# Performance work log

Measured on AMD Instinct MI355X. Metric: run time of the kernel, lower is better.

Reference implementation:

```python
import math
import jax, jax.numpy as jnp
from jax import lax

D_MODEL = 1024
BATCH = 4
SEQ = 8192
DEPTH = 2

GRID_W = 64
CTX_LEN = 256
N_BRANCH = 4
BRANCH_WIDTH = 256
POOL_WIDTH = 256
POOL_GROUPS = 4
POOL_GROUP_DIM = POOL_WIDTH // POOL_GROUPS
POOL_WINDOWS = (2, 4, 8, 16)
NA_HEADS = 4
NA_HEAD_DIM = 64
NA_WIDTH = NA_HEADS * NA_HEAD_DIM
NA_ROWS = 8
NA_COLS = 16
DIFF_HEADS = 4
DIFF_HEAD_DIM = 32
DIFF_QK_WIDTH = DIFF_HEADS * 2 * DIFF_HEAD_DIM
DIFF_V_WIDTH = DIFF_HEADS * 2 * DIFF_HEAD_DIM
MLA_HEADS = 4
MLA_NOPE_DIM = 64
MLA_ROPE_DIM = 32
MLA_V_DIM = 64
MLA_Q_RANK = 256
MLA_KV_RANK = 128
FFN_HIDDEN = 2816
N_ADA = 9
ROPE_BASE = 10000.0
Q_BLOCK = 128
NORM_EPS = 1e-6
NEG_INF = -1e30
MIX_SPLITS = (POOL_WIDTH, NA_WIDTH, NA_WIDTH, NA_WIDTH, DIFF_QK_WIDTH, DIFF_QK_WIDTH, DIFF_V_WIDTH, MLA_Q_RANK, MLA_KV_RANK, MLA_ROPE_DIM, N_BRANCH * D_MODEL)
MIX_IN_WIDTH = sum(MIX_SPLITS)


def rmsnorm(x, g):
    xf = x.astype(jnp.float32)
    y = xf * lax.rsqrt(jnp.mean(xf * xf, axis=-1, keepdims=True) + NORM_EPS)
    return (y * g.astype(jnp.float32)).astype(x.dtype)


def modulate(xn, shift, scale):
    return xn * (1 + scale) + shift


def swiglu(x, w_in, w_out):
    a, b = jnp.split(x @ w_in, 2, axis=-1)
    return (jax.nn.silu(a) * b) @ w_out


def split_heads(t, h):
    b, n, _ = t.shape
    return t.reshape(b, n, h, -1).transpose(0, 2, 1, 3)


def merge_heads(t):
    b, h, n, d = t.shape
    return t.transpose(0, 2, 1, 3).reshape(b, n, h * d)


def split_mix(proj):
    points, acc = [], 0
    for w in MIX_SPLITS[:-1]:
        acc += w
        points.append(acc)
    return jnp.split(proj, points, axis=-1)


def rope_tables(n, rot_dim):
    t = jnp.arange(n, dtype=jnp.int32)
    pos = jnp.stack([t // GRID_W, t % GRID_W], axis=0).astype(jnp.float32)
    half = rot_dim // 2
    inv = ROPE_BASE ** (-jnp.arange(0, half, 2, dtype=jnp.float32) / half)
    ang = pos[:, :, None] * inv
    return jnp.cos(ang), jnp.sin(ang)


def apply_axial_rope(x, cos, sin):
    half = x.shape[-1] // 2
    quarter = half // 2
    outs = []
    for a in range(2):
        xa = x[..., a * half:(a + 1) * half].astype(jnp.float32)
        x1, x2 = xa[..., :quarter], xa[..., quarter:]
        outs.append(x1 * cos[a] - x2 * sin[a])
        outs.append(x1 * sin[a] + x2 * cos[a])
    return jnp.concatenate(outs, axis=-1).astype(x.dtype)


def sweep_query_blocks(fn, q, axis):
    n = q.shape[axis]
    nb = n // Q_BLOCK
    qb = q.reshape(q.shape[:axis] + (nb, Q_BLOCK) + q.shape[axis + 1:])
    qb = jnp.moveaxis(qb, axis, 0)
    out = lax.map(fn, qb)
    out = jnp.moveaxis(out, 0, 2)
    return out.reshape(out.shape[:2] + (n, out.shape[-1]))


def softmax_attend(q, k, v, scale):
    s = jnp.einsum('bhqd,bhkd->bhqk', q, k).astype(jnp.float32) * scale
    p = jax.nn.softmax(s, axis=-1).astype(v.dtype)
    return jnp.einsum('bhqk,bhkd->bhqd', p, v)


def centred_mean_minus_self(u, w):
    n = u.shape[1]
    cs = jnp.cumsum(u.astype(jnp.float32), axis=1)
    cs = jnp.pad(cs, ((0, 0), (1, 0), (0, 0)))
    i = jnp.arange(n)
    lo = jnp.clip(i - w // 2, 0, n)
    hi = jnp.clip(i - w // 2 + w, 0, n)
    cnt = (hi - lo).astype(jnp.float32)
    mean = (cs[:, hi] - cs[:, lo]) / cnt[None, :, None]
    return mean.astype(u.dtype) - u


def pool_mixer(u, w_grp, scale):
    b, n, _ = u.shape
    ug = u.reshape(b, n, POOL_GROUPS, POOL_GROUP_DIM)
    pooled = jnp.stack([centred_mean_minus_self(ug[:, :, g], w) for g, w in enumerate(POOL_WINDOWS)], axis=2)
    y = jnp.einsum('bngc,gce->bnge', pooled, w_grp).reshape(b, n, POOL_WIDTH)
    return y * scale


def neighbourhood_attention(q, k, v, kc, vc, rpb):
    b, h, n, dh = q.shape
    rows = n // GRID_W
    kr = min(NA_ROWS, rows)
    scale = dh ** -0.5
    r = jnp.arange(rows)
    key_rows = jnp.clip(r - kr // 2, 0, rows - kr)[:, None] + jnp.arange(kr)[None, :]
    j = jnp.arange(GRID_W)
    col_start = jnp.clip(j - NA_COLS // 2, 0, GRID_W - NA_COLS)
    col_ok = (j[None, :] >= col_start[:, None]) & (j[None, :] < col_start[:, None] + NA_COLS)
    dr = key_rows - r[:, None]
    dc = jnp.clip(j[None, :] - j[:, None] + NA_COLS - 1, 0, 2 * NA_COLS - 2)
    bias = jnp.take(rpb[:, dr + NA_ROWS - 1], dc, axis=-1).astype(jnp.float32)
    bias = jnp.where(col_ok, bias, NEG_INF).transpose(0, 1, 3, 2, 4)
    qg = q.reshape(b, h, rows, GRID_W, dh)
    kg = k.reshape(b, h, rows, GRID_W, dh)[:, :, key_rows]
    vg = v.reshape(b, h, rows, GRID_W, dh)[:, :, key_rows]
    s_loc = jnp.einsum('bhrqd,bhrikd->bhrqik', qg, kg).astype(jnp.float32) * scale + bias[None]
    s_ctx = jnp.einsum('bhrqd,bhld->bhrql', qg, kc).astype(jnp.float32) * scale
    n_loc = kr * GRID_W
    s = jnp.concatenate([s_loc.reshape(b, h, rows, GRID_W, n_loc), s_ctx], axis=-1)
    p = jax.nn.softmax(s, axis=-1).astype(v.dtype)
    p_loc = p[..., :n_loc].reshape(b, h, rows, GRID_W, kr, GRID_W)
    out = jnp.einsum('bhrqik,bhrikd->bhrqd', p_loc, vg) + jnp.einsum('bhrql,bhld->bhrqd', p[..., n_loc:], vc)
    return out.reshape(b, h, n, dh)


def diff_heads(t):
    b, n, _ = t.shape
    return t.reshape(b, n, DIFF_HEADS, 2, DIFF_HEAD_DIM).transpose(0, 2, 3, 1, 4)


def diff_attend(q, k, v, lam):
    s = jnp.einsum('bhcqd,bhckd->bhcqk', q, k).astype(jnp.float32) * DIFF_HEAD_DIM ** -0.5
    p = jax.nn.softmax(s, axis=-1)
    w = (p[:, :, 0] - lam * p[:, :, 1]).astype(v.dtype)
    return jnp.einsum('bhqk,bhke->bhqe', w, v)


def mla_project(qa, kva, kr, lp, rope):
    q = split_heads(rmsnorm(qa, lp['mla_q_norm_g']) @ lp['mla_w_qb'], MLA_HEADS)
    kv = split_heads(rmsnorm(kva, lp['mla_kv_norm_g']) @ lp['mla_w_kvb'], MLA_HEADS)
    q_nope, q_rope = q[..., :MLA_NOPE_DIM], q[..., MLA_NOPE_DIM:]
    k_nope, v = kv[..., :MLA_NOPE_DIM], kv[..., MLA_NOPE_DIM:]
    kr = kr[:, None]
    if rope is not None:
        q_rope = apply_axial_rope(q_rope, *rope)
        kr = apply_axial_rope(kr, *rope)
    q = jnp.concatenate([q_nope, q_rope], axis=-1)
    k = jnp.concatenate([k_nope, jnp.broadcast_to(kr, k_nope.shape[:-1] + (MLA_ROPE_DIM,))], axis=-1)
    return q, k, v


def merge_branches(ys, gate, w_branch, w_out):
    b, n, _ = gate.shape
    g = jax.nn.sigmoid(gate).reshape(b, n, N_BRANCH, D_MODEL)
    merged = g[:, :, 0] * (ys[0] @ w_branch[0])
    for i in range(1, N_BRANCH):
        merged = merged + g[:, :, i] * (ys[i] @ w_branch[i])
    return merged @ w_out


def token_mixing(u, uc, lp, lam_init, rope_diff, rope_mla, ctx_out):
    (a_pool, a_nq, a_nk, a_nv, a_dq, a_dk, a_dv, a_mq, a_mkv, a_mkr, a_gate) = split_mix(u @ lp['mix_w_in'])
    (c_pool, c_nq, c_nk, c_nv, c_dq, c_dk, c_dv, c_mq, c_mkv, c_mkr, c_gate) = split_mix(uc @ lp['mix_w_in'])
    y_pool = pool_mixer(a_pool, lp['pool_w'], lp['pool_scale'])
    nk_c, nv_c = split_heads(c_nk, NA_HEADS), split_heads(c_nv, NA_HEADS)
    y_na = merge_heads(neighbourhood_attention(split_heads(a_nq, NA_HEADS), split_heads(a_nk, NA_HEADS), split_heads(a_nv, NA_HEADS), nk_c, nv_c, lp['na_rpb']))
    dl = lp['diff_lambda'].astype(jnp.float32)
    lam = jnp.exp(jnp.sum(dl[0] * dl[1])) - jnp.exp(jnp.sum(dl[2] * dl[3])) + lam_init
    dq = apply_axial_rope(diff_heads(a_dq), *rope_diff)
    dk = apply_axial_rope(diff_heads(a_dk), *rope_diff)
    dv = split_heads(a_dv, DIFF_HEADS)
    dq_c, dk_c, dv_c = diff_heads(c_dq), diff_heads(c_dk), split_heads(c_dv, DIFF_HEADS)
    dk_all = jnp.concatenate([dk, dk_c], axis=3)
    dv_all = jnp.concatenate([dv, dv_c], axis=2)
    d_out = sweep_query_blocks(lambda qb: diff_attend(qb, dk_all, dv_all, lam), dq, axis=3)
    def diff_post(o):
        return merge_heads(rmsnorm(o, lp['diff_subln_g']) * (1.0 - lam_init))
    y_diff = diff_post(d_out)
    mla_scale = (MLA_NOPE_DIM + MLA_ROPE_DIM) ** -0.5
    mq, mk, mv = mla_project(a_mq, a_mkv, a_mkr, lp, rope_mla)
    mq_c, mk_c, mv_c = mla_project(c_mq, c_mkv, c_mkr, lp, None)
    mk_all = jnp.concatenate([mk, mk_c], axis=2)
    mv_all = jnp.concatenate([mv, mv_c], axis=2)
    y_mla = merge_heads(sweep_query_blocks(lambda qb: softmax_attend(qb, mk_all, mv_all, mla_scale), mq, axis=2))
    y = merge_branches([y_pool, y_na, y_diff, y_mla], a_gate, lp['branch_w_out'], lp['mix_w_out'])
    if not ctx_out:
        return y, None
    yc_pool = pool_mixer(c_pool, lp['pool_w'], lp['pool_scale'])
    yc_na = merge_heads(softmax_attend(split_heads(c_nq, NA_HEADS), nk_c, nv_c, NA_HEAD_DIM ** -0.5))
    yc_diff = diff_post(diff_attend(dq_c, dk_c, dv_c, lam))
    yc_mla = merge_heads(softmax_attend(mq_c, mk_c, mv_c, mla_scale))
    yc = merge_branches([yc_pool, yc_na, yc_diff, yc_mla], c_gate, lp['branch_w_out'], lp['mix_w_out'])
    return y, yc


def trunk_layer(h, hc, ada_lat, ada_ctx, lp, lam_init, rope_diff, rope_mla, ctx_out):
    m = jnp.split(ada_lat[:, None, :], N_ADA, axis=-1)
    mc = jnp.split(ada_ctx[None, :], N_ADA, axis=-1)

    def ffn_update(t, mod, sub, ffn_idx):
        tn = modulate(rmsnorm(t, lp['norm_g'][sub]), mod[3 * sub], mod[3 * sub + 1])
        return t + 0.5 * mod[3 * sub + 2] * swiglu(tn, lp['ffn_w_in'][ffn_idx], lp['ffn_w_out'][ffn_idx])

    h = ffn_update(h, m, 0, 0)
    hc = ffn_update(hc, mc, 0, 0)
    u = modulate(rmsnorm(h, lp['norm_g'][1]), m[3], m[4])
    uc = modulate(rmsnorm(hc, lp['norm_g'][1]), mc[3], mc[4])
    y, yc = token_mixing(u, uc, lp, lam_init, rope_diff, rope_mla, ctx_out)
    h = h + m[5] * y
    h = ffn_update(h, m, 2, 1)
    if ctx_out:
        hc = hc + mc[5] * yc
        hc = ffn_update(hc, mc, 2, 1)
    return h, hc


def setup_inputs(seed: int = 0) -> dict:
    key = jax.random.key(seed)
# ... rest of the reference not shown
```

## Files before the change

### kernel.hip

```cpp
#include <hip/hip_runtime.h>
#include <hip/hip_cooperative_groups.h>
#include <cstdio>
namespace cg = cooperative_groups;

#define LAS __attribute__((address_space(3)))
typedef unsigned short bf16_t;
typedef short bf16x8 __attribute__((ext_vector_type(8)));
typedef short s16x4 __attribute__((ext_vector_type(4)));
typedef float f32x4 __attribute__((ext_vector_type(4)));
typedef float f32x16 __attribute__((ext_vector_type(16)));
typedef unsigned u32x4 __attribute__((ext_vector_type(4)));
typedef unsigned u32x2 __attribute__((ext_vector_type(2)));

#ifndef PROBE_MASK
#define PROBE_MASK 0
#endif
#ifndef N_LAUNCH_MODE
#define N_LAUNCH_MODE 1
#endif

constexpr int RL = 32768, RA = 33792, FH = 2816;
constexpr int PJW = 2304;
constexpr int C_NQ = 256, C_NK = 512, C_NV = 768, C_DQ = 1024, C_DK = 1280, C_DV = 1536, C_MQ = 1792, C_MKV = 2048, C_MKR = 2176;
constexpr float LOG2E = 1.4426950408889634f;
constexpr float NEPS = 1e-6f;
constexpr int XCD_BAR_WORDS_C = 3456;

constexpr size_t SZ_W1 = 2ull * 5632 * 1024 * 2, SZ_W2 = 2ull * 1024 * 2816 * 2, SZ_WM = 6400ull * 1024 * 2, SZ_WL = 1024ull * 384 * 2, SZ_WB = 4ull * 1024 * 256 * 2, SZ_WO = 1024ull * 1024 * 2;
constexpr size_t OFF_W1 = 0, OFF_W2 = OFF_W1 + SZ_W1, OFF_WM = OFF_W2 + SZ_W2, OFF_WL = OFF_WM + SZ_WM, OFF_WB = OFF_WL + SZ_WL, OFF_WO = OFF_WB + SZ_WB;
constexpr size_t OFF_HC = OFF_WO + SZ_WO;
constexpr size_t OFF_MOD = OFF_HC + 1024ull * 1024 * 4;
constexpr size_t OFF_ROPE = OFF_MOD + 2ull * 5 * 9216 * 4;
constexpr size_t OFF_RSTD = OFF_ROPE + 128 * 8 * 8;
constexpr size_t OFF_A = OFF_RSTD + (size_t)RA * 2 * 4;
constexpr size_t OFF_B = OFF_A + (size_t)RA * 1024 * 2;
constexpr size_t OFF_C = OFF_B + (size_t)RA * PJW * 2;
constexpr size_t OFF_D = OFF_C + (size_t)RA * 4096;
constexpr size_t OFF_MK = OFF_D + (size_t)RA * 384 * 2, OFF_MV = OFF_MK + (size_t)RA * 384 * 2;
constexpr size_t OFF_BAR = OFF_D + (size_t)RA * 1024 * 2;
constexpr size_t WS_END = OFF_BAR + XCD_BAR_WORDS_C * 4;

struct Params {
    const float *x, *c, *ctx, *c_ctx, *ada_w, *ada_b, *norm_g, *ffn_w_in, *ffn_w_out, *mix_w_in, *pool_w, *pool_scale, *na_rpb, *diff_lambda, *diff_subln_g,
        *mla_q_norm_g, *mla_kv_norm_g, *mla_w_qb, *mla_w_kvb, *branch_w_out, *mix_w_out, *final_norm_g;
    float* out; unsigned char* ws;
    int ph_lo, ph_hi;
};

typedef const __attribute__((address_space(4))) Params* PK;

typedef float f32x2_ __attribute__((ext_vector_type(2)));
typedef __bf16 bf16x2_ __attribute__((ext_vector_type(2)));
__device__ __forceinline__ unsigned cvt_pk_bf16(float lo, float hi) { const f32x2_ v = {lo, hi}; return __builtin_bit_cast(unsigned, __builtin_convertvector(v, bf16x2_)); }
__device__ __forceinline__ float bf_lo(unsigned u) { return __uint_as_float(u << 16); }
__device__ __forceinline__ float bf_hi(unsigned u) { return __uint_as_float(u & 0xffff0000u); }
__device__ __forceinline__ float fast_exp2(float x) { return __builtin_amdgcn_exp2f(x); }
__device__ __forceinline__ float fast_rcp(float x) { return __builtin_amdgcn_rcpf(x); }
__device__ __forceinline__ float sigmoidf_(float x) { return fast_rcp(1.0f + fast_exp2(-x * LOG2E)); }
__device__ __forceinline__ float shflx(float v, int m) {
    int lane = __builtin_amdgcn_mbcnt_hi(~0u, __builtin_amdgcn_mbcnt_lo(~0u, 0)); asm volatile("" : "+v"(lane));
    return __int_as_float(__builtin_amdgcn_ds_bpermute((lane ^ m) << 2, __float_as_int(v)));
}
__device__ __forceinline__ float wave_sum(float v) {
    v += shflx(v, 32); v += shflx(v, 16); v += shflx(v, 8); v += shflx(v, 4); v += shflx(v, 2); v += shflx(v, 1); return v;
}
__device__ __forceinline__ int opaque_tid() { int t = threadIdx.x; asm volatile("" : "+v"(t)); return t; }
__device__ __forceinline__ int opaque_bid() { int t = blockIdx.x; asm volatile("" : "+s"(t)); return t; }
__device__ __forceinline__ int opaque_gdim() { int t = gridDim.x; asm volatile("" : "+s"(t)); return t; }
__device__ __forceinline__ int clampi(int v, int lo, int hi) { return v < lo ? lo : (v > hi ? hi : v); }

#define XB_TMO      128
#define XB_XCNT(j)  (256  + 64 * (j))
#define XB_XSUB(j)  (1280 + 64 * (j))
#define XB_XGEN(j)  (2304 + 64 * (j))
#define XB_TOP      3328
#define XB_TOPGEN   3392
#define XCD_BAR_WORDS 3456
#define XB_SPIN_CAP (1u << 20)
__device__ __forceinline__ unsigned xb_ld(unsigned* p)              { return __hip_atomic_load(p, __ATOMIC_RELAXED, __HIP_MEMORY_SCOPE_AGENT); }
__device__ __forceinline__ unsigned xb_add(unsigned* p, unsigned v) { return __hip_atomic_fetch_add(p, v, __ATOMIC_RELAXED, __HIP_MEMORY_SCOPE_AGENT); }
__device__ __forceinline__ unsigned xb_xcc_id() { return (unsigned)__builtin_amdgcn_s_getreg((3 << 11) | 20) & 0xFu; }
#define XB_SPIN(cond, bar) do { unsigned _sp = 0; while (cond) { __builtin_amdgcn_s_sleep(1); \
    if ((++_sp & 255u) == 0u) { if (xb_ld(&(bar)[XB_TMO])) break; if (_sp > XB_SPIN_CAP) { atomicAdd(&(bar)[XB_TMO], 1u); break; } } } } while (0)
__device__ __forceinline__ void xcd_barrier_post(unsigned* bar) { if (opaque_tid() == 0) (void)xb_add(&bar[XB_XCNT(xb_xcc_id())], 1u); }
__device__ __forceinline__ void xcd_barrier_complete(unsigned* bar, unsigned x, unsigned& nloc, unsigned& nx) {
    const unsigned G = gridDim.x;
    unsigned sum, cnt, mine, sp = 0u;
    for (;;) {
        sum = 0u; cnt = 0u; mine = 0u;
#pragma unroll
        for (unsigned j = 0; j < 16; ++j) { const unsigned c = xb_ld(&bar[XB_XCNT(j)]); sum += c; cnt += (c > 0u) ? 1u : 0u; mine = (j == x) ? c : mine; }
        if (sum == G) break;
        __builtin_amdgcn_s_sleep(1);
        if ((++sp & 255u) == 0u) { if (xb_ld(&bar[XB_TMO])) break; if (sp > XB_SPIN_CAP) { atomicAdd(&bar[XB_TMO], 1u); break; } }
    }
    nloc = mine > 0u ? mine : 1u; nx = cnt > 0u ? cnt : 1u;
}
__device__ __forceinline__ void xcd_barrier(unsigned* bar, volatile LAS unsigned* st) {
    asm volatile("s_waitcnt vmcnt(0)" ::: "memory");
    __syncthreads();
    if (opaque_tid() == 0) {
        const unsigned x = xb_xcc_id();
        __builtin_amdgcn_s_waitcnt(0);
        unsigned nloc = st[0], nx = st[1];
        if (nloc == 0u) { xcd_barrier_complete(bar, x, nloc, nx); st[0] = nloc; st[1] = nx; }
        const unsigned old = xb_add(&bar[XB_XSUB(x)], 1u);
        const unsigned gen = old / nloc;
        if (old + 1u == (gen + 1u) * nloc) {
            __builtin_amdgcn_fence(__ATOMIC_RELEASE, "agent");
            asm volatile("s_waitcnt vmcnt(0)" ::: "memory");
            const unsigned og = xb_add(&bar[XB_TOP], 1u);
            const unsigned tg = og / nx;
            if (og + 1u == (tg + 1u) * nx) xb_add(&bar[XB_TOPGEN], 1u);
            else XB_SPIN(xb_ld(&bar[XB_TOPGEN]) == tg, bar);
            __builtin_amdgcn_fence(__ATOMIC_ACQUIRE, "agent");
            xb_add(&bar[XB_XGEN(x)], 1u);
            asm volatile("s_waitcnt vmcnt(0)" ::: "memory");
        } else {
            XB_SPIN(xb_ld(&bar[XB_XGEN(x)]) == gen, bar);
            __builtin_amdgcn_fence(__ATOMIC_ACQUIRE, "agent");
            asm volatile("s_waitcnt vmcnt(0)" ::: "memory");
        }
    }
    __syncthreads();
}

namespace pg8 {
constexpr int BM = 256, BK = 64, HALF = 128, HTB = HALF * BK * 2, STAGE_BYTES = 8 * HTB, NXCD = 8, WGM = 8;
__device__ __forceinline__ int lds_byte(int r, int c) { const int st = (r >> 4) * 2 + (c >> 5), rr = r & 15, cc = c & 31, ob = rr * 64 + cc * 2; return st * 1024 + (ob ^ (((ob >> 9) & 1) << 5)); }
__device__ __forceinline__ void stage_rc(int b, int& R, int& C) { const int st = b / 1024, sb = b % 1024, swz = sb ^ (((sb >> 9) & 1) << 5); R = (st >> 1) * 16 + swz / 64; C = (st & 1) * 32 + (swz % 64) / 2; }
__device__ __forceinline__ int perm32(int rho) { const int n = rho >> 4, i = rho & 15; return 8 * (i >> 2) + 4 * n + (i & 3); }
struct Unit { int pm, pn; };
struct Gemm { const bf16_t* A; const bf16_t* Bt; int M, N, K, lda, ldb; };
struct StaticOrder {
    int nM, nN, nwg, G, c;
    __device__ void init(int M, int N, int G_, int c_) { nM = M / BM; nN = N / BM; nwg = nM * nN; G = G_; c = c_; }
    __device__ bool next(int i, Unit& u) const {
        const long L = (long)i * G + c; if (L >= nwg) return false;
        int wgid = (int)L; { const int q = nwg / NXCD, r = nwg % NXCD, xcd = wgid % NXCD, off = wgid / NXCD; wgid = (xcd < r ? xcd * (q + 1) : r * (q + 1) + (xcd - r) * q) + off; }
        const int nig = WGM * nN, gid = wgid / nig, fm = gid * WGM, gsz = (nM - fm) < WGM ? (nM - fm) : WGM;
        u.pm = fm + ((wgid % nig) % gsz); u.pn = (wgid % nig) / gsz; return true;
    }
};

template <class Epi>
__device__ __forceinline__ void gemm_phase(LAS unsigned char* lds, const Gemm g, const StaticOrder& S, const Epi& E) {
    const int tid = opaque_tid(), wid = __builtin_amdgcn_readfirstlane(tid >> 6), lane = tid & 63, wr = wid >> 2, wc = wid & 3, fr = lane & 15, fq = lane >> 4;
    const int K = g.K, nt = K / BK;
    unsigned voffA[2], voffB[2];
#pragma unroll
    for (int i = 0; i < 2; ++i) { int R, C; stage_rc(tid * 16 + i * 8192, R, C); const int Rb = Epi::PERM ? ((R & ~31) + perm32(R & 31)) : R;
        voffA[i] = (unsigned)(R * g.lda + C) * 2u; voffB[i] = (unsigned)(Rb * g.ldb + C) * 2u; }
    const size_t kstep = (size_t)(BK * 2);
    const size_t hstepA = (size_t)HALF * g.lda * 2, hstepB = (size_t)HALF * g.ldb * 2;
    const size_t tstepA = 2 * hstepA, tstepB = 2 * hstepB;
    const unsigned ldsw = (unsigned)wid * 1024u;
    const int aoff = lds_byte(wr * 64 + fr, fq * 8), boff = lds_byte(wc * 32 + fr, fq * 8);
#define PG8_SA(b, h) (((b) * 2 + (h)) * HTB)
#define PG8_SB(b, h) ((4 + (b) * 2 + (h)) * HTB)
#define PG8_STAGE(bufoff, gbase, voff) do { _Pragma("unroll") for (int _i = 0; _i < 2; ++_i) \
        __builtin_amdgcn_global_load_lds((const unsigned*)((const char*)(gbase) + (voff)[_i]), (LAS unsigned*)(lds + (bufoff) + ldsw + _i * 8192), 16, 0, 0); } while (0)
#define PG8_LDA(dst, b, h) do { _Pragma("unroll") for (int m = 0; m < 4; ++m) _Pragma("unroll") for (int k = 0; k < 2; ++k) dst[m][k] = *(const LAS bf16x8*)(lds + PG8_SA(b, h) + aoff + m * 2048 + k * 1024); } while (0)
#define PG8_LDB(dst, b, h) do { _Pragma("unroll") for (int n = 0; n < 2; ++n) _Pragma("unroll") for (int k = 0; k < 2; ++k) dst[n][k] = *(const LAS bf16x8*)(lds + PG8_SB(b, h) + boff + n * 2048 + k * 1024); } while (0)
#define PG8_MMA(ai, bj, At, Bt) do { __builtin_amdgcn_s_setprio(1); _Pragma("unroll") for (int m = 0; m < 4; ++m) _Pragma("unroll") for (int n = 0; n < 2; ++n) _Pragma("unroll") for (int k = 0; k < 2; ++k) \
        acc[ai][bj][m][n] = __builtin_amdgcn_mfma_f32_16x16x32_bf16(Bt[n][k], At[m][k], acc[ai][bj][m][n], 0, 0, 0); __builtin_amdgcn_s_setprio(0); } while (0)
#define PG8_WAIT_V(n) asm volatile("s_waitcnt vmcnt(" #n ")" ::: "memory")
#define PG8_WAIT_L(n) asm volatile("s_waitcnt lgkmcnt(" #n ")" ::: "memory")
#define PG8_BAR __builtin_amdgcn_s_barrier()
#define PG8_SCHED __builtin_amdgcn_sched_barrier(0)
    Unit cur, nxt; int ui = 0;
    if (!S.next(0, cur)) return;
    f32x4 acc[2][2][4][2];
#pragma unroll
    for (int a = 0; a < 2; ++a)
#pragma unroll
        for (int b = 0; b < 2; ++b)
#pragma unroll
            for (int m = 0; m < 4; ++m)
#pragma unroll
                for (int n = 0; n < 2; ++n) acc[a][b][m][n] = (f32x4){0.f, 0.f, 0.f, 0.f};
    bf16x8 At[4][2], B0[2][2], B1[2][2];
    const char* cA = (const char*)g.A + (size_t)cur.pm * tstepA; const char* cB = (const char*)g.Bt + (size_t)cur.pn * tstepB;
    PG8_STAGE(PG8_SB(0, 0), cB, voffB); PG8_STAGE(PG8_SA(0, 0), cA, voffA); PG8_STAGE(PG8_SB(0, 1), cB + hstepB, voffB); PG8_STAGE(PG8_SA(0, 1), cA + hstepA, voffA);
    if (wr == 1) PG8_BAR;
    PG8_WAIT_V(4); PG8_BAR;
    PG8_STAGE(PG8_SB(1, 0), cB + kstep, voffB); PG8_STAGE(PG8_SA(1, 0), cA + kstep, voffA); PG8_STAGE(PG8_SB(1, 1), cB + hstepB + kstep, voffB);
    PG8_WAIT_V(6); PG8_BAR;
    for (;;) {
        const bool has_next = S.next(ui + 1, nxt);
        const char* nA = has_next ? (const char*)g.A + (size_t)nxt.pm * tstepA : cA; const char* nB = has_next ? (const char*)g.Bt + (size_t)nxt.pn * tstepB : cB;
        for (int t = 0; t < nt; t += 2) {
            const bool last = (t == nt - 2);
            const char* a1 = cA + (size_t)(t + 1) * kstep;
            const char* a2 = last ? nA : cA + (size_t)(t + 2) * kstep; const char* b2 = last ? nB : cB + (size_t)(t + 2) * kstep;
            const char* a3 = a2 + kstep; const char* b3 = b2 + kstep;
            PG8_LDB(B0, 0, 0); PG8_SCHED; PG8_LDA(At, 0, 0); PG8_STAGE(PG8_SA(1, 1), a1 + hstepA, voffA);
            PG8_WAIT_L(8); PG8_BAR; PG8_WAIT_L(0); PG8_MMA(0, 0, At, B0); PG8_BAR; PG8_SCHED;
            PG8_LDB(B1, 0, 1); PG8_STAGE(PG8_SB(0, 0), b2, voffB);
            PG8_BAR; PG8_WAIT_L(0); PG8_MMA(0, 1, At, B1); PG8_BAR;
// ... 34 lines not shown
#undef PG8_MMA
#undef PG8_WAIT_V
#undef PG8_WAIT_L
#undef PG8_BAR
#undef PG8_SCHED
}
}
using pg8::Unit;

__device__ __forceinline__ size_t g8_off(int row, int colg) { return ((size_t)(row >> 4) * 128 + (colg >> 5)) * 512 + (row & 15) * 32 + (colg & 31); }

struct EpiSwiglu {
    static constexpr bool HOOK = false;
    static constexpr bool PERM = true;
    bf16_t* HID;
    __device__ __forceinline__ void operator()(const f32x4 (&acc)[2][2][4][2], const Unit& u, int wr, int wc, int fr, int fq) const {
        const int row0 = u.pm * 256 + wr * 64 + fr, col0 = u.pn * 128 + wc * 32 + 8 * fq;
#pragma unroll
        for (int ai = 0; ai < 2; ++ai)
#pragma unroll
            for (int m = 0; m < 4; ++m) {
                const int row = row0 + ai * 128 + m * 16;
                float hv[8];
#pragma unroll
                for (int n = 0; n < 2; ++n)
#pragma unroll
                    for (int j = 0; j < 4; ++j) { const float a = acc[ai][0][m][n][j], b = acc[ai][1][m][n][j]; hv[4 * n + j] = a * sigmoidf_(a) * b; }
                u32x4 w; w.x = cvt_pk_bf16(hv[0], hv[1]); w.y = cvt_pk_bf16(hv[2], hv[3]); w.z = cvt_pk_bf16(hv[4], hv[5]); w.w = cvt_pk_bf16(hv[6], hv[7]);
                *(u32x4*)(HID + (size_t)row * FH + col0) = w;
            }
    }
};
struct EpiResid {
    static constexpr bool HOOK = false;
    static constexpr bool PERM = false;
    float* Hl; float* Hc; const float* gate; float coef;
    __device__ __forceinline__ void operator()(const f32x4 (&acc)[2][2][4][2], const Unit& u, int wr, int wc, int fr, int fq) const {
        const int row0 = u.pm * 256 + wr * 64 + fr, col0 = u.pn * 256 + wc * 32 + 4 * fq;
#pragma unroll
        for (int ai = 0; ai < 2; ++ai)
#pragma unroll
            for (int m = 0; m < 4; ++m) {
                const int row = row0 + ai * 128 + m * 16;
                float* hp = row < RL ? Hl + (size_t)row * 1024 : Hc + (size_t)(row - RL) * 1024;
                const float* gp = gate + (row < RL ? (row >> 13) : 4) * 9216;
#pragma unroll
                for (int bj = 0; bj < 2; ++bj)
#pragma unroll
                    for (int n = 0; n < 2; ++n) {
                        const int c = col0 + bj * 128 + n * 16;
                        const f32x4 g4 = *(const f32x4*)(gp + c); f32x4 h4 = *(const f32x4*)(hp + c);
                        h4 += (g4 * coef) * acc[ai][bj][m][n];
                        *(f32x4*)(hp + c) = h4;
                    }
            }
    }
};
struct EpiPJ {
    static constexpr bool HOOK = false;
    static constexpr bool PERM = true;
    bf16_t* PJ; unsigned char* G8;
    __device__ __forceinline__ void operator()(const f32x4 (&acc)[2][2][4][2], const Unit& u, int wr, int wc, int fr, int fq) const {
        const int row0 = u.pm * 256 + wr * 64 + fr, c0 = wc * 32 + 8 * fq;
        if (u.pn < 9) {
#pragma unroll
            for (int ai = 0; ai < 2; ++ai)
#pragma unroll
                for (int m = 0; m < 4; ++m) {
                    const int row = row0 + ai * 128 + m * 16;
#pragma unroll
                    for (int bj = 0; bj < 2; ++bj) {
                        const f32x4 v0 = acc[ai][bj][m][0], v1 = acc[ai][bj][m][1];
                        u32x4 w; w.x = cvt_pk_bf16(v0[0], v0[1]); w.y = cvt_pk_bf16(v0[2], v0[3]); w.z = cvt_pk_bf16(v1[0], v1[1]); w.w = cvt_pk_bf16(v1[2], v1[3]);
                        *(u32x4*)(PJ + (size_t)row * PJW + u.pn * 256 + bj * 128 + c0) = w;
                    }
                }
        } else {
#pragma unroll
            for (int ai = 0; ai < 2; ++ai)
#pragma unroll
                for (int m = 0; m < 4; ++m) {
                    const int row = row0 + ai * 128 + m * 16;
#pragma unroll
                    for (int bj = 0; bj < 2; ++bj) {
                        unsigned q[8];
#pragma unroll
                        for (int n = 0; n < 2; ++n)
#pragma unroll
                            for (int j = 0; j < 4; ++j) { int v = (int)(sigmoidf_(acc[ai][bj][m][n][j]) * 256.0f); q[4 * n + j] = (unsigned)(v > 255 ? 255 : v); }
                        u32x2 w; w.x = q[0] | (q[1] << 8) | (q[2] << 16) | (q[3] << 24); w.y = q[4] | (q[5] << 8) | (q[6] << 16) | (q[7] << 24);
                        *(u32x2*)(G8 + g8_off(row, (u.pn - 9) * 256 + bj * 128 + c0)) = w;
                    }
                }
        }
    }
};
struct EpiMLA {
    static constexpr bool HOOK = false;
    static constexpr bool PERM = true;
    bf16_t *MQ, *MK, *MV; const float* RSTD; const float2* RT;
    __device__ __forceinline__ void operator()(const f32x4 (&acc)[2][2][4][2], const Unit& u, int wr, int wc, int fr, int fq) const {
        const int row0 = u.pm * 256 + wr * 64 + fr;
#pragma unroll
        for (int bj = 0; bj < 2; ++bj) {
            const int cg0 = u.pn * 256 + bj * 128 + wc * 32;
            if (cg0 >= 896) continue;
// ... 109 lines not shown
            wt_rows64(dst, 1024, [&](int nl, int k) { const int np = j * 64 + nl, pn = np >> 8, wi = np & 255; const int col = wi < 128 ? pn * 128 + wi : FH + pn * 128 + (wi - 128); return src[(size_t)k * 5632 + col]; });
        } else if (it < 208) {
            const int q = it - 176, f = q / 16, j = q % 16; const float* src = p->ffn_w_out + ((size_t)(l * 2 + f) * FH) * 1024;
            bf16_t* dst = (bf16_t*)(ws + OFF_W2) + ((size_t)f * 1024 + j * 64) * FH;
            wt_rows64(dst, FH, [&](int nl, int k) { return src[(size_t)k * 1024 + j * 64 + nl]; });
        } else if (it < 308) {
            const int j = it - 208; const float* src = p->mix_w_in + (size_t)l * 1024 * 6304;
            bf16_t* dst = (bf16_t*)(ws + OFF_WM) + (size_t)j * 64 * 1024;
            wt_rows64(dst, 1024, [&](int nl, int k) { const int np = j * 64 + nl; const int col = np < 2208 ? np : (np < 2304 ? -1 : np - 96); return col < 0 ? 0.f : src[(size_t)k * 6304 + col]; });
        } else if (it < 324) {
            const int j = it - 308; const float* src = p->mix_w_out + (size_t)l * 1024 * 1024;
            bf16_t* dst = (bf16_t*)(ws + OFF_WO) + (size_t)j * 64 * 1024;
            wt_rows64(dst, 1024, [&](int nl, int k) { return src[(size_t)k * 1024 + j * 64 + nl]; });
        } else if (it < 372) {
            const int q = it - 324, bi = 1 + q / 16, j = q % 16; const float* src = p->branch_w_out + ((size_t)(l * 4 + bi) * 256) * 1024;
            bf16_t* dst = (bf16_t*)(ws + OFF_WB) + (size_t)j * 64 * 1024 + bi * 256;
            wt_rows64(dst, 256, [&](int nl, int k) { return src[(size_t)k * 1024 + j * 64 + nl]; }, 1024);
        } else if (it < 388) {
            const int j = it - 372; const float* wb = p->branch_w_out + ((size_t)(l * 4) * 256) * 1024; const float* pw = p->pool_w + (size_t)l * 4 * 64 * 64; const float* ps = p->pool_scale + l * 256;
            bf16_t* dst = (bf16_t*)(ws + OFF_WB) + (size_t)j * 64 * 1024;
            wt_rows64(dst, 256, [&](int nl, int k) { const int gI = k >> 6, n = j * 64 + nl; const float* pr = pw + (size_t)k * 64; float s = 0.f;
                for (int e = 0; e < 64; ++e) s += pr[e] * ps[gI * 64 + e] * wb[(size_t)(gI * 64 + e) * 1024 + n]; return s; }, 1024);
        } else if (it < 404) {
            const int j = it - 388; const float* wq = p->mla_w_qb + (size_t)l * 256 * 384; const float* wk = p->mla_w_kvb + (size_t)l * 128 * 512;
            const float* gq = p->mla_q_norm_g + l * 256; const float* gk = p->mla_kv_norm_g + l * 128;
            bf16_t* dst = (bf16_t*)(ws + OFF_WL) + (size_t)j * 64 * 384;
            wt_rows64(dst, 384, [&](int nl, int k) { const int n = j * 64 + nl;
                if (n < 384) return k < 256 ? gq[k] * wq[(size_t)k * 384 + n] : 0.f;
                if (n < 896) return k >= 256 ? gk[k - 256] * wk[(size_t)(k - 256) * 512 + (n - 384)] : 0.f;
                return 0.f; });
        } else if (it < 404 + 288) {
            const int q = it - 404, ll = q / 144, cb = q % 144;
            LAS float* sc = (LAS float*)lds;
            LAS float* red = (LAS float*)(lds + 5 * 1024 * 4);
            __syncthreads();
            for (int i = opaque_tid(); i < 5 * 1024; i += 512) { const int r = i >> 10, k = i & 1023; const float cv = r < 4 ? p->c[r * 1024 + k] : p->c_ctx[k]; sc[i] = cv * sigmoidf_(cv); }
            __syncthreads();
            const int jl = opaque_tid() & 63, kg = opaque_tid() >> 6; const int col = cb * 64 + jl;
            const float* wsrc = p->ada_w + (size_t)ll * 1024 * 9216 + col;
            float a0 = 0.f, a1 = 0.f, a2 = 0.f, a3 = 0.f, a4 = 0.f;
            for (int k = kg * 128; k < kg * 128 + 128; ++k) { const float wv = wsrc[(size_t)k * 9216]; a0 += sc[k] * wv; a1 += sc[1024 + k] * wv; a2 += sc[2048 + k] * wv; a3 += sc[3072 + k] * wv; a4 += sc[4096 + k] * wv; }
            red[(kg * 5 + 0) * 64 + jl] = a0; red[(kg * 5 + 1) * 64 + jl] = a1; red[(kg * 5 + 2) * 64 + jl] = a2; red[(kg * 5 + 3) * 64 + jl] = a3; red[(kg * 5 + 4) * 64 + jl] = a4;
            __syncthreads();
            if (opaque_tid() < 320) { const int r = opaque_tid() >> 6; float s = p->ada_b[ll * 9216 + col];
                for (int q2 = 0; q2 < 8; ++q2) s += red[(q2 * 5 + r) * 64 + jl];
                ((float*)(ws + OFF_MOD))[(size_t)(ll * 5 + r) * 9216 + col] = s; }
        } else {
            for (int i = opaque_tid(); i < 1024; i += 512) { const int pos = i >> 3, fi = i & 7; const float inv = exp2f(-(float)fi * 0.125f * 13.287712379549449f); const float ang = (float)pos * inv;
                ((float2*)(ws + OFF_ROPE))[i] = make_float2(cosf(ang), sinf(ang)); }
        }
    }
}

__device__ void norm_mod_phase(const float* srcL, const float* srcC, float* cpyL, float* cpyC, const float* g, const float* mod, bf16_t* TN, int nrows) {
    const int tid_ = opaque_tid(); const int lane = tid_ & 63, gw = opaque_bid() * 8 + (tid_ >> 6), nw = opaque_gdim() * 8;
    for (int row = gw; row < nrows; row += nw) {
        const bool lat = row < RL;
        const float* sp = lat ? srcL + (size_t)row * 1024 : srcC + (size_t)(row - RL) * 1024;
        const float* mp = mod + (lat ? (row >> 13) : 4) * 9216;
        f32x4 v[4]; float ss = 0.f;
#pragma unroll
        for (int j = 0; j < 4; ++j) { v[j] = *(const f32x4*)(sp + 256 * j + 4 * lane); ss += v[j][0] * v[j][0] + v[j][1] * v[j][1] + v[j][2] * v[j][2] + v[j][3] * v[j][3]; }
        if (cpyL) { float* cp = lat ? cpyL + (size_t)row * 1024 : cpyC + (size_t)(row - RL) * 1024;
#pragma unroll
            for (int j = 0; j < 4; ++j) *(f32x4*)(cp + 256 * j + 4 * lane) = v[j]; }
        ss = wave_sum(ss);
        const float rstd = rsqrtf(ss * (1.0f / 1024.0f) + NEPS);
#pragma unroll
        for (int j = 0; j < 4; ++j) {
            const int col = 256 * j + 4 * lane;
            const f32x4 gg = *(const f32x4*)(g + col), sh = *(const f32x4*)(mp + col), sc = *(const f32x4*)(mp + 1024 + col);
            float o[4];
#pragma unroll
            for (int e = 0; e < 4; ++e) o[e] = (v[j][e] * rstd * gg[e]) * (1.0f + sc[e]) + sh[e];
            u32x2 w; w.x = cvt_pk_bf16(o[0], o[1]); w.y = cvt_pk_bf16(o[2], o[3]);
            *(u32x2*)(TN + (size_t)row * 1024 + col) = w;
        }
    }
}
__device__ void final_norm_phase(float* H, const float* g) {
    const int tid_ = opaque_tid(); const int lane = tid_ & 63, gw = opaque_bid() * 8 + (tid_ >> 6), nw = opaque_gdim() * 8;
    for (int row = gw; row < RL; row += nw) {
        float* sp = H + (size_t)row * 1024; f32x4 v[4]; float ss = 0.f;
#pragma unroll
        for (int j = 0; j < 4; ++j) { v[j] = *(const f32x4*)(sp + 256 * j + 4 * lane); ss += v[j][0] * v[j][0] + v[j][1] * v[j][1] + v[j][2] * v[j][2] + v[j][3] * v[j][3]; }
        ss = wave_sum(ss);
        const float rstd = rsqrtf(ss * (1.0f / 1024.0f) + NEPS);
#pragma unroll
        for (int j = 0; j < 4; ++j) { const f32x4 gg = *(const f32x4*)(g + 256 * j + 4 * lane); *(f32x4*)(sp + 256 * j + 4 * lane) = v[j] * rstd * gg; }
    }
}

__device__ void prep_phase(PK p) {
    unsigned char* ws = p->ws;
    bf16_t* PJ = (bf16_t*)(ws + OFF_B); bf16_t* YB = (bf16_t*)(ws + OFF_A); bf16_t* MK = (bf16_t*)(ws + OFF_MK); float* RSTD = (float*)(ws + OFF_RSTD);
    const float2* RT = (const float2*)(ws + OFF_ROPE);
    const int tid_ = opaque_tid(); const int lane = tid_ & 63, gw = opaque_bid() * 8 + (tid_ >> 6), nw = opaque_gdim() * 8;
    for (int row = gw; row < RA; row += nw) {
        const bool lat = row < RL;
        int t, n; if (lat) { t = row & 8191; n = 8192; } else { t = (row - RL) & 255; n = 256; }
        const int sbase = row - t;
        bf16_t* prow = PJ + (size_t)row * PJW;
        {
            const int wdw = 2 << (lane >> 4); const int lo = max(t - wdw / 2, 0), hi = min(t - wdw / 2 + wdw, n);
            float s0 = 0.f, s1 = 0.f, s2 = 0.f, s3 = 0.f;
            for (int tt = lo; tt < hi; ++tt) { const u32x2 v = *(const u32x2*)(PJ + (size_t)(sbase + tt) * PJW + 4 * lane); s0 += bf_lo(v.x); s1 += bf_hi(v.x); s2 += bf_lo(v.y); s3 += bf_hi(v.y); }
            const float ic = 1.0f / (float)(hi - lo); const u32x2 sv = *(const u32x2*)(prow + 4 * lane);
            u32x2 w; w.x = cvt_pk_bf16(s0 * ic - bf_lo(sv.x), s1 * ic - bf_hi(sv.x)); w.y = cvt_pk_bf16(s2 * ic - bf_lo(sv.y), s3 * ic - bf_hi(sv.y));
            *(u32x2*)(YB + (size_t)row * 1024 + 4 * lane) = w;
        }
        {
            const u32x2 q = *(const u32x2*)(prow + C_MQ + 4 * lane); const unsigned kv = *(const unsigned*)(prow + C_MKV + 2 * lane);
            float sq = bf_lo(q.x) * bf_lo(q.x) + bf_hi(q.x) * bf_hi(q.x) + bf_lo(q.y) * bf_lo(q.y) + bf_hi(q.y) * bf_hi(q.y);
            float sk = bf_lo(kv) * bf_lo(kv) + bf_hi(kv) * bf_hi(kv);
            sq = wave_sum(sq); sk = wave_sum(sk);
// ... 183 lines not shown
        for (int dt = 0; dt < 2; ++dt)
#pragma unroll
            for (int rq = 0; rq < 4; ++rq) { const int dv = 32 * dt + 8 * rq + 4 * g; const f32x4 gg = *(const f32x4*)(sg + dv);
                u32x2 wv; wv.x = cvt_pk_bf16(O[0][dt][4 * rq] * rstd * gg[0], O[0][dt][4 * rq + 1] * rstd * gg[1]); wv.y = cvt_pk_bf16(O[0][dt][4 * rq + 2] * rstd * gg[2], O[0][dt][4 * rq + 3] * rstd * gg[3]);
                *(u32x2*)(op + dv) = wv; }
    } else {
#pragma unroll
        for (int dt = 0; dt < 2; ++dt)
#pragma unroll
            for (int rq = 0; rq < 4; ++rq) { const int dv = 32 * dt + 8 * rq + 4 * g;
                u32x2 wv; wv.x = cvt_pk_bf16(O[0][dt][4 * rq] * inv[0], O[0][dt][4 * rq + 1] * inv[0]); wv.y = cvt_pk_bf16(O[0][dt][4 * rq + 2] * inv[0], O[0][dt][4 * rq + 3] * inv[0]);
                *(u32x2*)(op + dv) = wv; }
    }
    __syncthreads();
}

__device__ void attn_phase(PK p, int l, LAS unsigned char* lds) {
    const float lam_init = (l == 0) ? 0.2f : 0.35550906759502f;
    const float* dl = p->diff_lambda + l * 128;
    float d01 = 0.f, d23 = 0.f;
    for (int i = 0; i < 32; ++i) { d01 += dl[i] * dl[32 + i]; d23 += dl[64 + i] * dl[96 + i]; }
    const float lam = expf(d01) - expf(d23) + lam_init;
    const int nItems = 1536 + (l == 0 ? 48 : 0);
    for (int it = opaque_bid(); it < nItems; it += opaque_gdim()) {
        if (it < 1536) {
            const int ty = it >> 9, idx = it & 511, b = idx >> 7, h = (idx >> 5) & 3, qb = idx & 31;
            if (ty == 0) attn_item<1>(p, l, lds, b, h, qb, false, lam, lam_init);
            else if (ty == 1) attn_item<2>(p, l, lds, b, h, qb, false, lam, lam_init);
            else attn_item<0>(p, l, lds, b, h, qb, false, lam, lam_init);
        } else {
            const int idx = it - 1536, ty = idx >> 4, b = (idx >> 2) & 3, h = idx & 3;
            if (ty == 0) attn_item<1>(p, l, lds, b, h, 0, true, lam, lam_init);
            else if (ty == 1) attn_item<2>(p, l, lds, b, h, 0, true, lam, lam_init);
            else attn_item<0>(p, l, lds, b, h, 0, true, lam, lam_init);
        }
    }
}

constexpr int PH_PER_LAYER = 14, N_PHASES = 2 * PH_PER_LAYER + 1;

__device__ __forceinline__ void run_phase(PK p, int ph, LAS unsigned char* lds, float rcoef) {
    unsigned char* ws = p->ws;
    pg8::StaticOrder S;
    if (ph == N_PHASES - 1) { final_norm_phase(p->out, p->final_norm_g); return; }
    int l = ph / PH_PER_LAYER; const int q = ph % PH_PER_LAYER;
#define OPQL asm volatile("" : "+s"(l))
#define HC ((float*)(ws + OFF_HC))
#define MOD ((const float*)(ws + OFF_MOD) + (size_t)l * 5 * 9216)
#define TN ((bf16_t*)(ws + OFF_A))
#define HID ((bf16_t*)(ws + OFF_B))
#define Mlate ((l == 0) ? RA : RL)
    switch (q) {
    case 0: OPQL; layer_prep_phase(p, l, lds); break;
    case 1: OPQL; if (l == 0) norm_mod_phase(p->x, p->ctx, p->out, HC, p->norm_g + (l * 3 + 0) * 1024, MOD, TN, RA);
            else norm_mod_phase(p->out, HC, nullptr, nullptr, p->norm_g + (l * 3 + 0) * 1024, MOD, TN, RA); break;
    case 2: case 12: { OPQL; const int f = (q == 2) ? 0 : 1; const int M = (q == 2) ? RA : Mlate;
        pg8::Gemm g{TN, (const bf16_t*)(ws + OFF_W1) + (size_t)f * 5632 * 1024, M, 5632, 1024, 1024, 1024}; S.init(M, 5632, opaque_gdim(), opaque_bid());
        EpiSwiglu E{HID}; pg8::gemm_phase(lds, g, S, E); } break;
    case 3: case 13: { OPQL; const int f = (q == 3) ? 0 : 1; const int M = (q == 3) ? RA : Mlate;
        pg8::Gemm g{HID, (const bf16_t*)(ws + OFF_W2) + (size_t)f * 1024 * FH, M, 1024, FH, FH, FH}; S.init(M, 1024, opaque_gdim(), opaque_bid());
        EpiResid E{p->out, HC, MOD + (q == 3 ? 2 : 8) * 1024, 0.5f * rcoef}; pg8::gemm_phase(lds, g, S, E); } break;
    case 4: OPQL; norm_mod_phase(p->out, HC, nullptr, nullptr, p->norm_g + (l * 3 + 1) * 1024, MOD + 3 * 1024, TN, RA); break;
    case 5: { OPQL; pg8::Gemm g{TN, (const bf16_t*)(ws + OFF_WM), RA, 6400, 1024, 1024, 1024}; S.init(RA, 6400, opaque_gdim(), opaque_bid());
        EpiPJ E{(bf16_t*)(ws + OFF_B), ws + OFF_C}; pg8::gemm_phase(lds, g, S, E); } break;
    case 6: prep_phase(p); break;
    case 7: { OPQL; pg8::Gemm g{(const bf16_t*)(ws + OFF_B) + C_MQ, (const bf16_t*)(ws + OFF_WL), RA, 1024, 384, PJW, 384}; S.init(RA, 1024, opaque_gdim(), opaque_bid());
        EpiMLA E{(bf16_t*)(ws + OFF_D), (bf16_t*)(ws + OFF_MK), (bf16_t*)(ws + OFF_MV), (const float*)(ws + OFF_RSTD), (const float2*)(ws + OFF_ROPE)}; pg8::gemm_phase(lds, g, S, E); } break;
    case 8: OPQL; attn_phase(p, l, lds); break;
    case 9: { OPQL; pg8::Gemm g{(const bf16_t*)(ws + OFF_A), (const bf16_t*)(ws + OFF_WB), Mlate, 1024, 1024, 1024, 1024}; S.init(Mlate, 1024, opaque_gdim(), opaque_bid());
        EpiMerge E{ws + OFF_C, (bf16_t*)(ws + OFF_D)}; pg8::gemm_phase(lds, g, S, E); } break;
    case 10: { OPQL; pg8::Gemm g{(const bf16_t*)(ws + OFF_D), (const bf16_t*)(ws + OFF_WO), Mlate, 1024, 1024, 1024, 1024}; S.init(Mlate, 1024, opaque_gdim(), opaque_bid());
        EpiResid E{p->out, HC, MOD + 5 * 1024, rcoef}; pg8::gemm_phase(lds, g, S, E); } break;
    case 11: OPQL; norm_mod_phase(p->out, HC, nullptr, nullptr, p->norm_g + (l * 3 + 2) * 1024, MOD + 6 * 1024, TN, Mlate); break;
    }
#undef OPQL
#undef HC
#undef MOD
#undef TN
#undef HID
#undef Mlate
}

__global__ void __launch_bounds__(512, 2) fwd_megakernel(Params p) {
    extern __shared__ __attribute__((aligned(16))) unsigned char shm[];
    LAS unsigned char* lds = (LAS unsigned char*)shm;
#if N_LAUNCH_MODE == 1
    cg::grid_group grid = cg::this_grid();
    const int ph_lo = p.ph_lo, ph_hi = p.ph_hi;
    volatile LAS unsigned* st = (volatile LAS unsigned*)(lds + pg8::STAGE_BYTES);
    unsigned* bar = (unsigned*)(p.ws + OFF_BAR);
    if (opaque_tid() < 4) st[opaque_tid()] = 0u;
    if (opaque_bid() == 0) for (int i = opaque_tid(); i < XCD_BAR_WORDS; i += 512) bar[i] = 0u;
    __syncthreads();
    for (int ph = ph_lo; ph < ph_hi; ++ph) {
        const int qq = ph % PH_PER_LAYER;
        const int nrep = (PROBE_MASK && ph < N_PHASES - 1 && qq != 6 && ((PROBE_MASK >> qq) & 1)) ? 2 : 1;
        for (int rep = 0; rep < nrep; ++rep) {
            PK pk = (PK)__builtin_amdgcn_kernarg_segment_ptr();
            asm volatile("" : "+s"(pk));
            run_phase(pk, ph, lds, (PROBE_MASK & 0x2408) ? (rep ? 0.0f : 1.0f) : 1.0f);
            if (ph == ph_lo && rep == 0) { grid.sync(); xcd_barrier_post(bar); }
            else if (ph + 1 < ph_hi || rep + 1 < nrep) xcd_barrier(bar, st);
        }
    }
#else
    const int ph_lo = p.ph_lo, ph_hi = p.ph_hi;
    for (int ph = ph_lo; ph < ph_hi; ++ph) { PK pk = (PK)__builtin_amdgcn_kernarg_segment_ptr(); asm volatile("" : "+s"(pk)); run_phase(pk, ph, lds, 1.0f); }
#endif
}

extern "C" void kernel_launch(void* const* d_in, const int* in_sizes, int n_in, void* d_out, int out_size, void* d_ws, size_t ws_size, hipStream_t stream) {
    constexpr int LDS_BYTES = pg8::STAGE_BYTES + 16;
    static int grid_blocks = 0;
    if (grid_blocks == 0) {
        if (n_in != 22 || ws_size < WS_END) { fprintf(stderr, "kernel_launch: unexpected inputs (n_in %d, ws %zu < %zu)\n", n_in, ws_size, (size_t)WS_END); grid_blocks = -1; return; }
        int dev = 0, cus = 0, per_cu = 0;
        hipGetDevice(&dev); hipDeviceGetAttribute(&cus, hipDeviceAttributeMultiprocessorCount, dev);
        if (hipFuncSetAttribute((const void*)fwd_megakernel, hipFuncAttributeMaxDynamicSharedMemorySize, LDS_BYTES) != hipSuccess) { fprintf(stderr, "hipFuncSetAttribute failed\n"); grid_blocks = -1; return; }
        if (hipOccupancyMaxActiveBlocksPerMultiprocessor(&per_cu, (const void*)fwd_megakernel, 512, LDS_BYTES) != hipSuccess || per_cu < 1) per_cu = 1;
        (void)hipGetLastError();
        grid_blocks = cus * 1;
    }
    if (grid_blocks < 0) return;
    Params hp{};
    const float** pp = (const float**)&hp;
    for (int i = 0; i < 22; ++i) pp[i] = (const float*)d_in[i];
// ... 11 lines not shown
```

Baseline: 7.377 ms.

## Split-K context rows of residual GEMMs into partial buffers reduced in norm phase

The residual-output GEMMs (FFN down-projections and mix output) now run the latent rows through the normal tiled schedule. The 1024 context rows are handled separately as split-K single-tile units that write gated partial products into a new workspace buffer. The following norm/modulation phase sums those partials into the context stream before normalising. This is meant to remove the tail imbalance caused by the few context tiles. In exchange it adds extra fp32 partial-buffer traffic, and correctness depends on the split counts (11 or 4) matching what the next norm reads.

```diff
diff --git a/kernel.hip b/kernel.hip
--- a/kernel.hip
+++ b/kernel.hip
@@ -38,7 +38,8 @@
 constexpr size_t OFF_D = OFF_C + (size_t)RA * 4096;
 constexpr size_t OFF_MK = OFF_D + (size_t)RA * 384 * 2, OFF_MV = OFF_MK + (size_t)RA * 384 * 2;
 constexpr size_t OFF_BAR = OFF_D + (size_t)RA * 1024 * 2;
-constexpr size_t WS_END = OFF_BAR + XCD_BAR_WORDS_C * 4;
+constexpr size_t OFF_PB = OFF_BAR + 16384;
+constexpr size_t WS_END = OFF_PB + 11ull * 1024 * 1024 * 4;
 
 struct Params {
     const float *x, *c, *ctx, *c_ctx, *ada_w, *ada_b, *norm_g, *ffn_w_in, *ffn_w_out, *mix_w_in, *pool_w, *pool_scale, *na_rpb, *diff_lambda, *diff_subln_g,
@@ -143,8 +144,12 @@
     }
 };
 
-template <class Epi>
-__device__ __forceinline__ void gemm_phase(LAS unsigned char* lds, const Gemm g, const StaticOrder& S, const Epi& E) {
+struct SingleUnit {
+    int pm, pn; bool has;
+    __device__ bool next(int i, Unit& u) const { if (i > 0 || !has) return false; u.pm = pm; u.pn = pn; return true; }
+};
+template <class Epi, class Sched>
+__device__ __forceinline__ void gemm_phase(LAS unsigned char* lds, const Gemm g, const Sched& S, const Epi& E) {
     const int tid = opaque_tid(), wid = __builtin_amdgcn_readfirstlane(tid >> 6), lane = tid & 63, wr = wid >> 2, wc = wid & 3, fr = lane & 15, fq = lane >> 4;
     const int K = g.K, nt = K / BK;
     unsigned voffA[2], voffB[2];
@@ -285,6 +290,28 @@
                         const f32x4 g4 = *(const f32x4*)(gp + c); f32x4 h4 = *(const f32x4*)(hp + c);
                         h4 += (g4 * coef) * acc[ai][bj][m][n];
                         *(f32x4*)(hp + c) = h4;
+                    }
+            }
+    }
+};
+struct EpiPartial {
+    static constexpr bool HOOK = false;
+    static constexpr bool PERM = false;
+    float* PB; const float* gate; float coef;
+    __device__ __forceinline__ void operator()(const f32x4 (&acc)[2][2][4][2], const Unit& u, int wr, int wc, int fr, int fq) const {
+        const int row0 = u.pm * 256 + wr * 64 + fr - RL, col0 = u.pn * 256 + wc * 32 + 4 * fq;
+#pragma unroll
+        for (int ai = 0; ai < 2; ++ai)
+#pragma unroll
+            for (int m = 0; m < 4; ++m) {
+                float* hp = PB + (size_t)(row0 + ai * 128 + m * 16) * 1024;
+#pragma unroll
+                for (int bj = 0; bj < 2; ++bj)
+#pragma unroll
+                    for (int n = 0; n < 2; ++n) {
+                        const int c = col0 + bj * 128 + n * 16;
+                        const f32x4 g4 = *(const f32x4*)(gate + c);
+                        *(f32x4*)(hp + c) = (g4 * coef) * acc[ai][bj][m][n];
                     }
             }
     }
@@ -500,7 +527,7 @@
     }
 }
 
-__device__ void norm_mod_phase(const float* srcL, const float* srcC, float* cpyL, float* cpyC, const float* g, const float* mod, bf16_t* TN, int nrows) {
+__device__ void norm_mod_phase(const float* srcL, const float* srcC, float* cpyL, float* cpyC, const float* g, const float* mod, bf16_t* TN, int nrows, const float* pb, int nsl) {
     const int tid_ = opaque_tid(); const int lane = tid_ & 63, gw = opaque_bid() * 8 + (tid_ >> 6), nw = opaque_gdim() * 8;
     for (int row = gw; row < nrows; row += nw) {
         const bool lat = row < RL;
@@ -508,7 +535,17 @@
         const float* mp = mod + (lat ? (row >> 13) : 4) * 9216;
         f32x4 v[4]; float ss = 0.f;
 #pragma unroll
-        for (int j = 0; j < 4; ++j) { v[j] = *(const f32x4*)(sp + 256 * j + 4 * lane); ss += v[j][0] * v[j][0] + v[j][1] * v[j][1] + v[j][2] * v[j][2] + v[j][3] * v[j][3]; }
+        for (int j = 0; j < 4; ++j) v[j] = *(const f32x4*)(sp + 256 * j + 4 * lane);
+        if (!lat && nsl > 0) {
+            for (int sl = 0; sl < nsl; ++sl) { const float* pp = pb + ((size_t)sl * 1024 + (row - RL)) * 1024;
+#pragma unroll
+                for (int j = 0; j < 4; ++j) v[j] += *(const f32x4*)(pp + 256 * j + 4 * lane); }
+            float* wp = (float*)sp;
+#pragma unroll
+            for (int j = 0; j < 4; ++j) *(f32x4*)(wp + 256 * j + 4 * lane) = v[j];
+        }
+#pragma unroll
+        for (int j = 0; j < 4; ++j) ss += v[j][0] * v[j][0] + v[j][1] * v[j][1] + v[j][2] * v[j][2] + v[j][3] * v[j][3];
         if (cpyL) { float* cp = lat ? cpyL + (size_t)row * 1024 : cpyC + (size_t)(row - RL) * 1024;
 #pragma unroll
             for (int j = 0; j < 4; ++j) *(f32x4*)(cp + 256 * j + 4 * lane) = v[j]; }
@@ -798,15 +835,12 @@
 #define Mlate ((l == 0) ? RA : RL)
     switch (q) {
     case 0: OPQL; layer_prep_phase(p, l, lds); break;
-    case 1: OPQL; if (l == 0) norm_mod_phase(p->x, p->ctx, p->out, HC, p->norm_g + (l * 3 + 0) * 1024, MOD, TN, RA);
-            else norm_mod_phase(p->out, HC, nullptr, nullptr, p->norm_g + (l * 3 + 0) * 1024, MOD, TN, RA); break;
+    case 1: OPQL; if (l == 0) norm_mod_phase(p->x, p->ctx, p->out, HC, p->norm_g + (l * 3 + 0) * 1024, MOD, TN, RA, nullptr, 0);
+            else norm_mod_phase(p->out, HC, nullptr, nullptr, p->norm_g + (l * 3 + 0) * 1024, MOD, TN, RA, (const float*)(ws + OFF_PB), 11); break;
     case 2: case 12: { OPQL; const int f = (q == 2) ? 0 : 1; const int M = (q == 2) ? RA : Mlate;
         pg8::Gemm g{TN, (const bf16_t*)(ws + OFF_W1) + (size_t)f * 5632 * 1024, M, 5632, 1024, 1024, 1024}; S.init(M, 5632, opaque_gdim(), opaque_bid());
         EpiSwiglu E{HID}; pg8::gemm_phase(lds, g, S, E); } break;
-    case 3: case 13: { OPQL; const int f = (q == 3) ? 0 : 1; const int M = (q == 3) ? RA : Mlate;
-        pg8::Gemm g{HID, (const bf16_t*)(ws + OFF_W2) + (size_t)f * 1024 * FH, M, 1024, FH, FH, FH}; S.init(M, 1024, opaque_gdim(), opaque_bid());
-        EpiResid E{p->out, HC, MOD + (q == 3 ? 2 : 8) * 1024, 0.5f * rcoef}; pg8::gemm_phase(lds, g, S, E); } break;
-    case 4: OPQL; norm_mod_phase(p->out, HC, nullptr, nullptr, p->norm_g + (l * 3 + 1) * 1024, MOD + 3 * 1024, TN, RA); break;
+    case 4: OPQL; norm_mod_phase(p->out, HC, nullptr, nullptr, p->norm_g + (l * 3 + 1) * 1024, MOD + 3 * 1024, TN, RA, (const float*)(ws + OFF_PB), 11); break;
     case 5: { OPQL; pg8::Gemm g{TN, (const bf16_t*)(ws + OFF_WM), RA, 6400, 1024, 1024, 1024}; S.init(RA, 6400, opaque_gdim(), opaque_bid());
         EpiPJ E{(bf16_t*)(ws + OFF_B), ws + OFF_C}; pg8::gemm_phase(lds, g, S, E); } break;
     case 6: prep_phase(p); break;
@@ -815,9 +849,27 @@
     case 8: OPQL; attn_phase(p, l, lds); break;
     case 9: { OPQL; pg8::Gemm g{(const bf16_t*)(ws + OFF_A), (const bf16_t*)(ws + OFF_WB), Mlate, 1024, 1024, 1024, 1024}; S.init(Mlate, 1024, opaque_gdim(), opaque_bid());
         EpiMerge E{ws + OFF_C, (bf16_t*)(ws + OFF_D)}; pg8::gemm_phase(lds, g, S, E); } break;
-    case 10: { OPQL; pg8::Gemm g{(const bf16_t*)(ws + OFF_D), (const bf16_t*)(ws + OFF_WO), Mlate, 1024, 1024, 1024, 1024}; S.init(Mlate, 1024, opaque_gdim(), opaque_bid());
-        EpiResid E{p->out, HC, MOD + 5 * 1024, rcoef}; pg8::gemm_phase(lds, g, S, E); } break;
-    case 11: OPQL; norm_mod_phase(p->out, HC, nullptr, nullptr, p->norm_g + (l * 3 + 2) * 1024, MOD + 6 * 1024, TN, Mlate); break;
+    case 3: case 13: case 10: { OPQL;
+        const bool isout = (q == 10); const int f = (q == 13) ? 1 : 0;
+        const bf16_t* A = isout ? (const bf16_t*)(ws + OFF_D) : (const bf16_t*)HID;
+        const bf16_t* Bt = isout ? (const bf16_t*)(ws + OFF_WO) : (const bf16_t*)(ws + OFF_W2) + (size_t)f * 1024 * FH;
+        const int K = isout ? 1024 : FH;
+        const float* gate = MOD + (isout ? 5 : (q == 3 ? 2 : 8)) * 1024;
+        const float coef = (isout ? 1.0f : 0.5f) * rcoef;
+        const bool withctx = (q == 3) || (l == 0);
+        { pg8::Gemm g{A, Bt, RL, 1024, K, K, K}; S.init(RL, 1024, opaque_gdim(), opaque_bid());
+          EpiResid E{p->out, HC, gate, coef}; pg8::gemm_phase(lds, g, S, E); }
+        if (withctx) {
+            const int nsu = 16 * (K / 256);
+            for (int su = opaque_bid(); su < nsu; su += opaque_gdim()) {
+                const int ks = su >> 4, pmn = su & 15;
+                pg8::SingleUnit SU; SU.pm = 128 + (pmn >> 2); SU.pn = pmn & 3; SU.has = true;
+                pg8::Gemm g2{A + ks * 256, Bt + ks * 256, RA, 1024, 256, K, K};
+                EpiPartial E2{(float*)(ws + OFF_PB) + (size_t)ks * 1024 * 1024, gate + 4 * 9216, coef}; pg8::gemm_phase(lds, g2, SU, E2);
+            }
+        }
+    } break;
+    case 11: OPQL; norm_mod_phase(p->out, HC, nullptr, nullptr, p->norm_g + (l * 3 + 2) * 1024, MOD + 6 * 1024, TN, Mlate, (const float*)(ws + OFF_PB), 4); break;
     }
 #undef OPQL
 #undef HC
```

Result: no change. 7.277 ms (-1.4%).
